# Kernel tuning notes

Measured on AMD Instinct MI355X. Metric: run time of the kernel, lower is better.

Reference implementation:

```python
import jax, jax.numpy as jnp
from jax import lax
import numpy as np

D_MODEL = 2048
BATCH = 4
SEQ = 8192
DEPTH = 4
DEC_BATCH = 8
DEC_SEQ = 32
PAST_LEN = 1024

CHUNK = 64
CONV_DIM = D_MODEL // 4
CONV_WIDTH = 3
ATT_HEAD_DIM = 128
ATT_DIM = D_MODEL // 2
ATT_HEADS = ATT_DIM // ATT_HEAD_DIM
BAND_CHUNKS = 8
BAND_PAST = BAND_CHUNKS * CHUNK
BAND_LEN = BAND_PAST + CHUNK
MAX_REL = 128
ML_HEAD_DIM = 128
ML_DIM = D_MODEL // 4
ML_HEADS = ML_DIM // ML_HEAD_DIM
D_FF = 4 * D_MODEL
EPS = 1e-6
NEG_INF = -1e30
IN_SPLITS = (CONV_DIM, CONV_DIM, CONV_DIM, ATT_DIM, ATT_DIM, ATT_DIM, ML_DIM, ML_DIM, ML_DIM, ML_DIM, ML_HEADS, ML_HEADS)
IN_DIM = sum(IN_SPLITS)


def rmsnorm(x, g):
    xf = x.astype(jnp.float32)
    y = xf * lax.rsqrt(jnp.mean(xf * xf, axis=-1, keepdims=True) + EPS)
    return (y * g.astype(jnp.float32)).astype(x.dtype)


def split_proj(proj):
    idx = [int(i) for i in np.cumsum(IN_SPLITS)[:-1]]
    return jnp.split(proj, idx, axis=-1)


def short_conv(xa, gate_b, gate_c, conv_w, buf):
    u = gate_c * xa
    u_ext = jnp.concatenate([buf.astype(u.dtype), u], axis=1)
    L = u.shape[1]
    y = sum(conv_w[j] * u_ext[:, j:j + L] for j in range(CONV_WIDTH))
    return gate_b * y, u_ext[:, -(CONV_WIDTH - 1):]


def band_attention(q, k, v, q_pos, k_pos, k_valid, rel_bias):
    s = jnp.einsum('bqhd,bkhd->bhqk', q, k).astype(jnp.float32) * (ATT_HEAD_DIM ** -0.5)
    rel = jnp.clip(q_pos[:, None] - k_pos[None, :], -MAX_REL, MAX_REL) + MAX_REL
    s = s + rel_bias.astype(jnp.float32)[:, rel][None]
    s = jnp.where(k_valid[None, None, None, :], s, NEG_INF)
    p = jax.nn.softmax(s, axis=-1)
    return jnp.einsum('bhqk,bkhd->bqhd', p.astype(v.dtype), v)


def prompt_attention(q, k, v, rel_bias):
    B, L = q.shape[0], q.shape[1]
    nc = L // CHUNK
    pad = ((0, 0), (BAND_PAST, 0), (0, 0), (0, 0))
    kp = jnp.pad(k, pad)
    vp = jnp.pad(v, pad)

    def one_chunk(c):
        start = c * CHUNK
        qc = lax.dynamic_slice_in_dim(q, start, CHUNK, axis=1)
        kb = lax.dynamic_slice_in_dim(kp, start, BAND_LEN, axis=1)
        vb = lax.dynamic_slice_in_dim(vp, start, BAND_LEN, axis=1)
        q_pos = start + jnp.arange(CHUNK)
        k_pos = start - BAND_PAST + jnp.arange(BAND_LEN)
        return band_attention(qc, kb, vb, q_pos, k_pos, k_pos >= 0, rel_bias)

    out = lax.map(one_chunk, jnp.arange(nc))
    return out.transpose(1, 0, 2, 3, 4).reshape(B, L, ATT_HEADS, ATT_HEAD_DIM)


def mlstm_chunk(state, q, k, v, log_i, log_f):
    c0, n0, m0 = state
    L = q.shape[2]
    b = jnp.cumsum(log_f, axis=-1)
    causal = jnp.tril(jnp.ones((L, L), dtype=bool))
    d = jnp.where(causal, b[..., :, None] - b[..., None, :] + log_i[..., None, :], -jnp.inf)
    inter = b + m0[..., None]
    m = jnp.maximum(inter, jnp.max(d, axis=-1))
    w_intra = jnp.exp(d - m[..., None])
    w_inter = jnp.exp(inter - m)
    s = jnp.einsum('bhtd,bhsd->bhts', q, k) * w_intra
    num = w_inter[..., None] * jnp.einsum('bhtd,bhde->bhte', q, c0) + jnp.einsum('bhts,bhse->bhte', s, v)
    den = w_inter * jnp.einsum('bhtd,bhd->bht', q, n0) + jnp.sum(s, axis=-1)
    h = num / jnp.maximum(jnp.abs(den), jnp.exp(-m))[..., None]
    b_last = b[..., -1]
    g = b_last[..., None] - b + log_i
    m_new = jnp.maximum(b_last + m0, jnp.max(g, axis=-1))
    w_state = jnp.exp(g - m_new[..., None])
    decay = jnp.exp(b_last + m0 - m_new)
    kw = k * w_state[..., None]
    c_new = decay[..., None, None] * c0 + jnp.einsum('bhsd,bhse->bhde', kw, v)
    n_new = decay[..., None] * n0 + jnp.sum(kw, axis=2)
    return (c_new, n_new, m_new), h


def mlstm_prompt(q, k, v, li, lf):
    B, L = q.shape[0], q.shape[1]
    nc = L // CHUNK

    def to_chunks4(a):
        return a.reshape(B, nc, CHUNK, ML_HEADS, ML_HEAD_DIM).transpose(1, 0, 3, 2, 4)

    def to_chunks3(a):
        return a.reshape(B, nc, CHUNK, ML_HEADS).transpose(1, 0, 3, 2)

    init = (jnp.zeros((B, ML_HEADS, ML_HEAD_DIM, ML_HEAD_DIM), jnp.float32),
            jnp.zeros((B, ML_HEADS, ML_HEAD_DIM), jnp.float32),
            jnp.zeros((B, ML_HEADS), jnp.float32))

    def step(carry, xs):
        return mlstm_chunk(carry, *xs)

    xs = (to_chunks4(q), to_chunks4(k), to_chunks4(v), to_chunks3(li), to_chunks3(lf))
    final, h = lax.scan(step, init, xs)
    h = h.transpose(1, 0, 3, 2, 4).reshape(B, L, ML_HEADS, ML_HEAD_DIM)
    return h, final


def mlstm_sample(q, k, v, li, lf, state):
    st = tuple(a.astype(jnp.float32) for a in state)
    new_state, h = mlstm_chunk(st, q.transpose(0, 2, 1, 3), k.transpose(0, 2, 1, 3), v.transpose(0, 2, 1, 3),
                               li.transpose(0, 2, 1), lf.transpose(0, 2, 1))
    return h.transpose(0, 2, 1, 3), new_state


def trunk_layer(x, conv_buf, past_k, past_v, ml_state, norm_mix_g, w_in, conv_w, q_norm_g, k_norm_g, rel_bias,
                b_igate, b_fgate, mlstm_norm_g, w_out, norm_mlp_g, w_up, w_down):
    B, L, _ = x.shape
    h = rmsnorm(x, norm_mix_g)
    xa, gb, gc, q, k, v, mq, mk, mv, mo, ig, fg = split_proj(h @ w_in)
    ya, conv_new = short_conv(xa, gb, gc, conv_w, conv_buf)
    q = rmsnorm(q.reshape(B, L, ATT_HEADS, ATT_HEAD_DIM), q_norm_g)
    k = rmsnorm(k.reshape(B, L, ATT_HEADS, ATT_HEAD_DIM), k_norm_g)
    v = v.reshape(B, L, ATT_HEADS, ATT_HEAD_DIM)
    if past_k is None:
        att = prompt_attention(q, k, v, rel_bias)
        keep = min(BAND_PAST, L)
        k_rows, v_rows = k[:, L - keep:], v[:, L - keep:]
    else:
        lc = past_k.shape[1]
        kb = jnp.concatenate([past_k.astype(k.dtype), k], axis=1)
        vb = jnp.concatenate([past_v.astype(v.dtype), v], axis=1)
        k_pos = jnp.arange(-lc, L)
        att = band_attention(q, kb, vb, jnp.arange(L), k_pos, jnp.ones((lc + L,), dtype=bool), rel_bias)
        k_rows, v_rows = k, v
    mq = mq.reshape(B, L, ML_HEADS, ML_HEAD_DIM).astype(jnp.float32)
    mk = mk.reshape(B, L, ML_HEADS, ML_HEAD_DIM).astype(jnp.float32) * (ML_HEAD_DIM ** -0.5)
    mv = mv.reshape(B, L, ML_HEADS, ML_HEAD_DIM).astype(jnp.float32)
    li = (ig + b_igate).astype(jnp.float32)
    lf = jax.nn.log_sigmoid((fg + b_fgate).astype(jnp.float32))
    if ml_state is None:
        h_ml, ml_new = mlstm_prompt(mq, mk, mv, li, lf)
    else:
        h_ml, ml_new = mlstm_sample(mq, mk, mv, li, lf, ml_state)
    yc = rmsnorm(h_ml, mlstm_norm_g.reshape(ML_HEADS, ML_HEAD_DIM)).astype(x.dtype)
    yc = yc * jax.nn.sigmoid(mo).reshape(B, L, ML_HEADS, ML_HEAD_DIM)
    mixed = jnp.concatenate([ya, att.reshape(B, L, ATT_DIM), yc.reshape(B, L, ML_DIM)], axis=-1)
    x = x + mixed @ w_out
    h2 = rmsnorm(x, norm_mlp_g)
    x = x + jnp.square(jax.nn.relu(h2 @ w_up)) @ w_down
    return x, conv_new, k_rows, v_rows, ml_new


def setup_inputs(seed: int = 0) -> dict:
    key = jax.random.key(seed)
    ks = jax.random.split(key, 24)

    def nrm(k, shape, scale):
        return jax.random.normal(k, shape, jnp.float32) * scale

    att_rows = min(BAND_PAST, PAST_LEN)
    return {
        "x_prompt": nrm(ks[0], (BATCH, SEQ, D_MODEL), 1.0),
        "x_sample": nrm(ks[1], (DEC_BATCH, DEC_SEQ, D_MODEL), 1.0),
        "cache_att_k": nrm(ks[2], (DEPTH, DEC_BATCH, att_rows, ATT_HEADS, ATT_HEAD_DIM), 1.0),
        "cache_att_v": nrm(ks[3], (DEPTH, DEC_BATCH, att_rows, ATT_HEADS, ATT_HEAD_DIM), 1.0),
        "state_conv": nrm(ks[4], (DEPTH, DEC_BATCH, CONV_WIDTH - 1, CONV_DIM), 1.0),
        "state_mlstm_c": nrm(ks[5], (DEPTH, DEC_BATCH, ML_HEADS, ML_HEAD_DIM, ML_HEAD_DIM), 0.5),
        "state_mlstm_n": nrm(ks[6], (DEPTH, DEC_BATCH, ML_HEADS, ML_HEAD_DIM), 0.5),
        "state_mlstm_m": nrm(ks[7], (DEPTH, DEC_BATCH, ML_HEADS), 1.0),
        "norm_mix_g": 1.0 + nrm(ks[8], (DEPTH, D_MODEL), 0.05),
        "w_in": nrm(ks[9], (DEPTH, D_MODEL, IN_DIM), D_MODEL ** -0.5),
        "conv_w": nrm(ks[10], (DEPTH, CONV_WIDTH, CONV_DIM), CONV_WIDTH ** -0.5),
        "q_norm_g": 1.0 + nrm(ks[11], (DEPTH, ATT_HEAD_DIM), 0.05),
        "k_norm_g": 1.0 + nrm(ks[12], (DEPTH, ATT_HEAD_DIM), 0.05),
        "rel_bias": nrm(ks[13], (DEPTH, ATT_HEADS, 2 * MAX_REL + 1), 0.2),
        "b_igate": nrm(ks[14], (DEPTH, ML_HEADS), 0.1),
        "b_fgate": jnp.linspace(3.0, 6.0, ML_HEADS, dtype=jnp.float32)[None, :] + nrm(ks[15], (DEPTH, ML_HEADS), 0.1),
        "mlstm_norm_g": 1.0 + nrm(ks[16], (DEPTH, ML_DIM), 0.05),
        "w_out": nrm(ks[17], (DEPTH, D_MODEL, D_MODEL), D_MODEL ** -0.5),
        "norm_mlp_g": 1.0 + nrm(ks[18], (DEPTH, D_MODEL), 0.05),
        "w_up": nrm(ks[19], (DEPTH, D_MODEL, D_FF), D_MODEL ** -0.5),
        "w_down": nrm(ks[20], (DEPTH, D_FF, D_MODEL), D_FF ** -0.5),
    }


def reference(x_prompt, x_sample, cache_att_k, cache_att_v, state_conv, state_mlstm_c, state_mlstm_n, state_mlstm_m,
              norm_mix_g, w_in, conv_w, q_norm_g, k_norm_g, rel_bias, b_igate, b_fgate, mlstm_norm_g, w_out,
              norm_mlp_g, w_up, w_down):
    yp, ys = x_prompt, x_sample
    pc, pk, pv, pcc, pn, pm = [], [], [], [], [], []
    sc, sk, sv, scc, sn, sm = [], [], [], [], [], []
    for l in range(DEPTH):
        params = (norm_mix_g[l], w_in[l], conv_w[l], q_norm_g[l], k_norm_g[l], rel_bias[l], b_igate[l], b_fgate[l],
                  mlstm_norm_g[l], w_out[l], norm_mlp_g[l], w_up[l], w_down[l])
        zero_buf = jnp.zeros((yp.shape[0], CONV_WIDTH - 1, CONV_DIM), yp.dtype)
        yp, cb, kr, vr, (c_, n_, m_) = trunk_layer(yp, zero_buf, None, None, None, *params)
        pc.append(cb); pk.append(kr); pv.append(vr); pcc.append(c_); pn.append(n_); pm.append(m_)
        ys, cb, kr, vr, (c_, n_, m_) = trunk_layer(ys, state_conv[l], cache_att_k[l], cache_att_v[l],
                                                   (state_mlstm_c[l], state_mlstm_n[l], state_mlstm_m[l]), *params)
        sc.append(cb); sk.append(kr); sv.append(vr); scc.append(c_); sn.append(n_); sm.append(m_)
    p_conv, p_k, p_v = jnp.stack(pc), jnp.stack(pk), jnp.stack(pv)
    p_c, p_n, p_m = jnp.stack(pcc), jnp.stack(pn), jnp.stack(pm)
    s_conv, s_k, s_v = jnp.stack(sc), jnp.stack(sk), jnp.stack(sv)
    s_c, s_n, s_m = jnp.stack(scc), jnp.stack(sn), jnp.stack(sm)
    return (yp, ys, p_conv, p_k, p_v, p_c, p_n, p_m, s_conv, s_k, s_v, s_c, s_n, s_m)
```

## Files before the change

### kernel.hip

```cpp
#include <hip/hip_runtime.h>
#include <cstdio>
#include <cstdint>

#ifndef MK_PER_PHASE
#define MK_PER_PHASE 0
#endif

#ifndef PH_EN
#define PH_EN 0x3ff
#endif
#ifndef PE_EN
#define PE_EN 0xf
#endif
#ifndef WGM_B
#define WGM_B 4
#endif
#ifndef WGM_F
#define WGM_F 4
#endif
#ifndef WGM_H
#define WGM_H 4
#endif
#ifndef WGM_I
#define WGM_I 4
// ... 801 lines not shown
        MFIN[bh] = m; }
    __syncthreads();
    const unsigned gt = (unsigned)c.vcu * NTHREADS + c.tid, NT = (unsigned)c.G * NTHREADS;
    constexpr unsigned PER = (unsigned)HD * HD + HD;
    for (unsigned i = gt; i < 16u * PER; i += NT) {
        const int bh = (int)(i / PER); const int e = (int)(i % PER); const bool isn = e >= HD * HD; const int en = e - HD * HD;
        const float* src = isn ? NL + (size_t)bh * NGRP * HD + en : CL + (size_t)bh * NGRP * HD * HD + e;
        const size_t sstep = isn ? HD : (size_t)HD * HD;
        float x[NGRP];
#pragma unroll
        for (int g = 0; g < NGRP; ++g) x[g] = src[(size_t)g * sstep];
        float C = 0.f;
#pragma unroll
        for (int g = 0; g < NGRP; ++g) {
            const size_t u = (size_t)bh * NGRP + g;
            if (isn) N0[u * HD + en] = C; else C0[u * HD * HD + e] = (bf16)(cvtpk(C, 0.f) & 0xffffu);
            C = DEC[bh * NGRP + g] * C + WLO[bh * NGRP + g] * x[g];
        }
        const int b = bh >> 2, h = bh & 3;
        if (isn) a.out[O_PN + ((size_t)(l * NB + b) * MH + h) * HD + en] = C;
        else a.out[O_PC + ((size_t)(l * NB + b) * MH + h) * HD * HD + e] = C;
        if (e == 0) a.out[O_PM + (size_t)(l * NB + b) * MH + h] = MFIN[bh];
    }
}

constexpr float ATT_C = 0.088388347648318440f * LOG2E;
constexpr float THR2 = 8.f * LOG2E;
struct DmaMap { unsigned k0, k1, v0, v1; };
__device__ __forceinline__ DmaMap dma_map(int lane, int wave, int LD) {
    DmaMap m; unsigned kk_[2], vv_[2];
#pragma unroll
    for (int i = 0; i < 2; ++i) { const int o = (wave + 8 * i) * 1024 + lane * 16;
        const int row = o >> 8, c16 = ((o >> 4) & 15) ^ (row & 7); kk_[i] = (unsigned)(row * LD + c16 * 8) * 2u;
        const int sub = o >> 9, kk = ((sub >> 2) << 3) | ((o >> 6) & 7), k = (kk & ~0xC) | ((kk & 4) << 1) | ((kk & 8) >> 1), cc = ((sub & 3) << 5) | ((o & 63) >> 1); vv_[i] = (unsigned)(k * LD + cc) * 2u; }
    m.k0 = kk_[0]; m.k1 = kk_[1]; m.v0 = vv_[0]; m.v1 = vv_[1]; return m;
}
__device__ __forceinline__ void glds16s(const void* sbase, unsigned voff, unsigned lds_dst) { unsigned keep;
    asm volatile("s_mov_b32 %0, m0\n\ts_mov_b32 m0, %3\n\ts_nop 0\n\tglobal_load_lds_dwordx4 %1, %2\n\ts_mov_b32 m0, %0" : "=&s"(keep) : "v"(voff), "s"(sbase), "s"(lds_dst) : "memory"); }
__device__ __forceinline__ void dma_fill(LAS unsigned char* lds, int slot, int wave, const bf16* Ta, unsigned a0, unsigned a1, const bf16* Tb, unsigned b0, unsigned b1) {
    const unsigned d = (unsigned)(uintptr_t)lds + (unsigned)(slot * 32768 + wave * 1024);
    glds16s(Ta, a0, d); glds16s(Ta, a1, d + 8192u); glds16s(Tb, b0, d + 16384u); glds16s(Tb, b1, d + 24576u);
}
#define RING_WAIT_BAR(N) do { asm volatile("s_waitcnt vmcnt(" #N ") lgkmcnt(0)" ::: "memory"); __builtin_amdgcn_s_barrier(); asm volatile("" ::: "memory"); } while (0)

__device__ __forceinline__ float fma_s(float a, float b, float c) { float d; asm("v_fma_f32 %0, %1, %2, %3" : "=v"(d) : "v"(a), "v"(b), "v"(c)); return d; }
__device__ __forceinline__ float add_s(float a, float b) { float d; asm("v_add_f32 %0, %1, %2" : "=v"(d) : "v"(a), "v"(b)); return d; }
#define ATT_SCORE_SOFTMAX(j, slotk)                                                                                                           \
    {   const int K_lds = ldsb + (slotk) * 16384;                                                                                              \
        f32x16 p0, p1; qkt(p0, p1, K_lds, qr, r32, hi);                                                                                       \
        STEP_FILL();                                                             \
        const int Rl = R0 + r32 - 64 * (j);                                                                                                   \
        const int relmin = R0 - 64 * (j) - 63;                                                                                                \
        if (relmin >= 128) { const float bc = BR[0];                                                                                           \
            _Pragma("unroll") for (int r = 0; r < 16; ++r) { p0[r] = fma_s(p0[r], ATT_C, bc); p1[r] = fma_s(p1[r], ATT_C, bc); }                \
        } else {                                                                                                                               \
            const LAS float* bp = BR + (64 + 128 - Rl + 4 * hi);                                                                               \
            _Pragma("unroll") for (int r = 0; r < 16; ++r) { p0[r] = fma_s(p0[r], ATT_C, bp[(r & 3) + 8 * (r >> 2)]); p1[r] = fma_s(p1[r], ATT_C, bp[32 + (r & 3) + 8 * (r >> 2)]); } \
        }                                                                                                                                      \
        const int nvalid = kend - 64 * (j);                                                                                                    \
        if (nvalid < 64) { asm volatile("" ::: "memory");                           \
            _Pragma("unroll") for (int r = 0; r < 16; ++r) { const int kk = crow(r, hi); if (kk >= nvalid) p0[r] = -1e30f; if (kk + 32 >= nvalid) p1[r] = -1e30f; } \
        }                                                                                                                                      \
        float pmax = p0[0];                                                                                                                    \
        _Pragma("unroll") for (int r = 1; r < 16; ++r) pmax = fmaxf(pmax, p0[r]);                                                              \
        _Pragma("unroll") for (int r = 0; r < 16; ++r) pmax = fmaxf(pmax, p1[r]);                                                              \
        pmax = half_swap_max(pmax);                                                                                                            \
        if (!__all(pmax - m_reg <= THR2)) {                                                                                                    \
            const float mn = fmaxf(m_reg, pmax); const float alpha = __builtin_amdgcn_exp2f(m_reg - mn); m_reg = mn;                           \
            l_reg *= alpha;                                                                                                                    \
            if (hi == 0) al_l[r32] = alpha; asm volatile("s_waitcnt lgkmcnt(0)" ::: "memory");                                               \
            _Pragma("unroll") for (int r = 0; r < 16; ++r) { const float al = al_l[crow(r, hi)];                                               \
                _Pragma("unroll") for (int d = 0; d < 4; ++d) o[d][r] *= al; }                                                                 \
        }                                                                                                                                      \
        float ps = 0.f;                                                                                                                        \
        _Pragma("unroll") for (int r = 0; r < 16; ++r) { p0[r] = __builtin_amdgcn_exp2f(p0[r] - m_reg); p1[r] = __builtin_amdgcn_exp2f(p1[r] - m_reg); ps = add_s(ps, add_s(p0[r], p1[r])); } \
        l_reg += half_swap_add(ps);                                                                                                            \
        PK4(p0, 0, pa0); PK4(p0, 8, pa1); PK4(p1, 0, pa2); PK4(p1, 8, pa3);                                                                    \
    }
__device__ __forceinline__ void attn_unit(const Ctx& c, const bf16* __restrict__ Qb, int LDQ, int qrow, const bf16* __restrict__ Kh, const bf16* __restrict__ Vh, int LDK, int NT, int alo, int ahi, int kend,
                                          int R0  , const float* __restrict__ bias_g, bf16* __restrict__ Ob, int LDO, bool do_store, const float* __restrict__ qgain = nullptr, int rot = 0) {
    int tid = c.tid; asm volatile("" : "+v"(tid));
    const int wid = c.wave, lane = tid & 63, r32 = lane & 31, hi = lane >> 5;
    const int ldsb = (int)(uintptr_t)c.lds;
    constexpr int VRING = 49152;
    LAS float* wsf = (LAS float*)(c.lds + 114688) + wid * 64; LAS float* li_l = wsf; LAS float* al_l = wsf + 32;
    LAS float* BR = (LAS float*)(c.lds + SCR_OFF);
    asm volatile("s_waitcnt lgkmcnt(0)" ::: "memory"); __builtin_amdgcn_s_barrier(); asm volatile("" ::: "memory");
    const DmaMap dm = dma_map(lane, wid, LDK);
    const size_t tile_step = (size_t)64 * LDK;
    const unsigned dbase = (unsigned)ldsb + (unsigned)wid * 1024u;
#define ATT_FILL(kt_, vt_, sk_, sv_) do { const unsigned dk_ = dbase + (unsigned)(sk_) * 16384u, dv_ = dbase + VRING + (unsigned)(sv_) * 16384u; \
        glds16s(kt_, dm.k0, dk_); glds16s(kt_, dm.k1, dk_ + 8192u); glds16s(vt_, dm.v0, dv_); glds16s(vt_, dm.v1, dv_ + 8192u); } while (0)
#define TIDX(s_) ((s_) + rot - (((s_) + rot) >= NT ? NT : 0))
    { const int t0_ = TIDX(0), t1_ = TIDX(1);
      ATT_FILL(Kh + t0_ * tile_step, Vh + t0_ * tile_step, 0, 0);
      ATT_FILL(Kh + t1_ * tile_step, Vh + t1_ * tile_step, 1, 1); }
    if (tid < 321) { const int i = tid - 64; BR[tid] = bias_g[256 - (i < 0 ? 0 : i)] * LOG2E; }
    float m_reg = -1e30f, l_reg = 0.f; f32x16 o[4] = {f32x16{}, f32x16{}, f32x16{}, f32x16{}}; bf16x8 qr[8];
    { const bf16* Qw = Qb + (size_t)(qrow + r32) * LDQ + hi * 8;
#pragma unroll
      for (int d0 = 0; d0 < 8; ++d0) qr[d0] = *(const bf16x8*)(Qw + d0 * 16); }
    if (qgain) {
        float f[8][8]; float ss = 0.f;
#pragma unroll
        for (int d0 = 0; d0 < 8; ++d0) { const u32x4 w = *reinterpret_cast<const u32x4*>(&qr[d0]);
            f[d0][0] = bflo(w.x); f[d0][1] = bfhi(w.x); f[d0][2] = bflo(w.y); f[d0][3] = bfhi(w.y); f[d0][4] = bflo(w.z); f[d0][5] = bfhi(w.z); f[d0][6] = bflo(w.w); f[d0][7] = bfhi(w.w);
#pragma unroll
            for (int i = 0; i < 8; ++i) ss += f[d0][i] * f[d0][i]; }
        ss = half_swap_add(ss);
        const float rq = fast_rsqrt(ss * (1.f / HD) + EPS);
#pragma unroll
        for (int d0 = 0; d0 < 8; ++d0) { const f32x4 g0 = *(const f32x4*)(qgain + d0 * 16 + hi * 8), g1 = *(const f32x4*)(qgain + d0 * 16 + hi * 8 + 4);
            u32x4 s; s.x = cvtpk(f[d0][0] * rq * g0[0], f[d0][1] * rq * g0[1]); s.y = cvtpk(f[d0][2] * rq * g0[2], f[d0][3] * rq * g0[3]);
            s.z = cvtpk(f[d0][4] * rq * g1[0], f[d0][5] * rq * g1[1]); s.w = cvtpk(f[d0][6] * rq * g1[2], f[d0][7] * rq * g1[3]);
            qr[d0] = *reinterpret_cast<bf16x8*>(&s); }
    }
#pragma unroll
    for (int d0 = 0; d0 < 8; ++d0) { u32x4 w = *reinterpret_cast<u32x4*>(&qr[d0]); asm volatile("" : "+v"(w)); qr[d0] = *reinterpret_cast<bf16x8*>(&w); }
    asm volatile("" ::: "memory");
    const bool skew = wid >= 4;
    bf16x8 pa0 = bf16x8{}, pa1 = bf16x8{}, pa2 = bf16x8{}, pa3 = bf16x8{};
    int sk = 0, sv = 0;
    bool pact = false;
    for (int j = 0; j < NT; ++j) {
        if (j + 1 < NT) RING_WAIT_BAR(4); else RING_WAIT_BAR(0);
#define STEP_FILL() do { if (j + 2 < NT) { const int fk = sk >= 1 ? sk - 1 : 2, fv = sv >= 2 ? sv - 2 : sv + 2; const int tf = TIDX(j + 2); ATT_FILL(Kh + tf * tile_step, Vh + tf * tile_step, fk, fv); } } while (0)
        const int jt = TIDX(j);
        const bool act = (jt >= alo && jt <= ahi);
        if (skew && pact) { const int svp = sv >= 1 ? sv - 1 : 3; pv_d0(o, ldsb + VRING + svp * 16384 + v_rd_base(lane), pa0, pa1, pa2, pa3); }
        pact = act;
        if (act) { ATT_SCORE_SOFTMAX(jt, sk); } else STEP_FILL();
        if (!skew && act) pv_d0(o, ldsb + VRING + sv * 16384 + v_rd_base(lane), pa0, pa1, pa2, pa3);
        sk = sk == 2 ? 0 : sk + 1; sv = (sv + 1) & 3;
    }
    if (skew && pact) { const int svp = sv >= 1 ? sv - 1 : 3; pv_d0(o, ldsb + VRING + svp * 16384 + v_rd_base(lane), pa0, pa1, pa2, pa3); }
#undef STEP_FILL
#undef TIDX
#undef ATT_FILL
    if (hi == 0) li_l[r32] = l_reg;
    RING_WAIT_BAR(0);
    const int ost = ldsb + wid * 8192;
#pragma unroll
    for (int r = 0; r < 16; ++r) { const int orow = crow(r, hi); const float rl = __builtin_amdgcn_rcpf(li_l[orow]);
#pragma unroll
        for (int d0 = 0; d0 < 4; ++d0) *(LAS bf16*)(uintptr_t)(unsigned)(ost + orow * 256 + (d0 * 32 + r32) * 2) = (bf16)(cvtpk(o[d0][r] * rl, 0.f) & 0xffffu); }
    asm volatile("s_waitcnt lgkmcnt(0)" ::: "memory");
    if (do_store) {
#pragma unroll
        for (int i = 0; i < 8; ++i) { const int ch = i * 64 + lane, row = ch >> 4, c16 = ch & 15;
            const u32x4 w = *(const LAS u32x4*)(uintptr_t)(unsigned)(ost + row * 256 + c16 * 16);
            *(u32x4*)(Ob + (size_t)(qrow + row) * LDO + c16 * 8) = w; }
    }
}
#undef ATT_SCORE_SOFTMAX

__device__ __forceinline__ void m3_unit(const Args& a, const Ctx& c, int l, int unit) {
    const int g = unit & 31, bh = unit >> 5, b = bh >> 2, h = bh & 3;
    const bf16* PROJ = (const bf16*)(a.ws + WS_BIG); bf16* MIX = (bf16*)(a.ws + WS_H);
    const float* GATE = (const float*)(a.ws + WS_GATE);
    int tid = c.tid; asm volatile("" : "+v"(tid));
    const int wid = c.wave, lane = tid & 63, r32 = lane & 31, hi = lane >> 5;
    LAS float* scr = (LAS float*)(c.lds + SCR_OFF);
    LAS float* A_S = scr;
    LAS float* M_T = scr + 256;
    LAS float* B_T = scr + 512;
    LAS float* N0L = scr + 768;
    LAS float* TOT = scr + 896;
    const int ldsb = (int)(uintptr_t)c.lds;
    LAS float* wsf = (LAS float*)(c.lds + 98304) + wid * 64;
    const int row0 = b * SEQ + g * 256;
    const float m0 = ((const float*)(a.ws + WS_MSC))[(size_t)unit * 4 + 2];
    asm volatile("s_waitcnt vmcnt(0) lgkmcnt(0)" ::: "memory"); __builtin_amdgcn_s_barrier(); asm volatile("" ::: "memory");
    const DmaMap dm = dma_map(lane, wid, NPROJ); const DmaMap dc = dma_map(lane, wid, HD);
    const bf16* kt = PROJ + (size_t)row0 * NPROJ + C_MK + h * HD; const bf16* vt = PROJ + (size_t)row0 * NPROJ + C_MV + h * HD;
    const bf16* C0 = (const bf16*)(a.ws + WS_C0) + (size_t)unit * HD * HD;
    const size_t tile_step = (size_t)64 * NPROJ;
    dma_fill(c.lds, 0, wid, kt, dm.k0, dm.k1, vt, dm.v0, dm.v1);
    dma_fill(c.lds, 1, wid, kt + tile_step, dm.k0, dm.k1, vt + tile_step, dm.v0, dm.v1);
    float li = 0.f, lf = 0.f;
    if (tid < 256) { li = GATE[(size_t)(row0 + tid) * 8 + h]; lf = GATE[(size_t)(row0 + tid) * 8 + 4 + h]; }
    if (tid < 128) N0L[tid] = ((const float*)(a.ws + WS_N0))[(size_t)unit * HD + tid];
    const float bc = scan256_sum(lf, tid, lane, wid, TOT);
    const float as = li - bc;
    const float cm = scan256_max(tid < 256 ? as : -3.0e38f, tid, lane, wid, TOT);
    if (tid < 256) { A_S[tid] = as; M_T[tid] = fmaxf(m0, cm); B_T[tid] = bc; }
    bf16x8 qr[8];
    const int trow = wid * 32 + r32;
    { const bf16* Qw = PROJ + (size_t)(row0 + trow) * NPROJ + C_MQ + h * HD + hi * 8;
#pragma unroll
      for (int d0 = 0; d0 < 8; ++d0) qr[d0] = *(const bf16x8*)(Qw + d0 * 16); }
    __syncthreads();
    const float Mt = M_T[trow];
    f32x16 o[4] = {f32x16{}, f32x16{}, f32x16{}, f32x16{}};
    float rowsum = 0.f, qn = 0.f;
    const float winter = fast_exp(m0 - Mt);
    const int ci = wid >> 1;
    int slot = 0;
#pragma unroll 1
    for (int j = 0; j < 4; ++j) {
        RING_WAIT_BAR(4);
        { const int fs = slot >= 1 ? slot - 1 : 2;
          if (j + 2 < 4) dma_fill(c.lds, fs, wid, kt + (size_t)(j + 2) * tile_step, dm.k0, dm.k1, vt + (size_t)(j + 2) * tile_step, dm.v0, dm.v1);
          else if (j == 2) dma_fill(c.lds, fs, wid, C0, dc.v0, dc.v1, C0 + 64 * HD, dc.v0, dc.v1); }
        const int S_lds = ldsb + slot * 32768;
        int r32l = r32; asm volatile("" : "+v"(r32l));
        if (j <= ci) {
            f32x16 p0, p1; qkt(p0, p1, S_lds, qr, r32l, hi);
#pragma unroll
            for (int r = 0; r < 16; ++r) { const int s0 = 64 * j + crow(r, hi), s1 = s0 + 32;
                const float w0 = (s0 <= trow) ? fast_exp(A_S[s0] - Mt) * 0.08838834764831845f : 0.f, w1 = (s1 <= trow) ? fast_exp(A_S[s1] - Mt) * 0.08838834764831845f : 0.f;
                p0[r] *= w0; p1[r] *= w1; rowsum += p0[r] + p1[r]; }
            bf16x8 pa0, pa1, pa2, pa3;
            PK4(p0, 0, pa0); PK4(p0, 8, pa1); PK4(p1, 0, pa2); PK4(p1, 8, pa3);
            pv_d0(o, S_lds + 16384 + v_rd_base(lane), pa0, pa1, pa2, pa3);
        }
        slot = slot == 2 ? 0 : slot + 1;
    }
    RING_WAIT_BAR(0);
    {
        const int S_lds = ldsb + slot * 32768;
#pragma unroll
        for (int hf = 0; hf < 2; ++hf) {
            bf16x8 qs[4];
#pragma unroll
            for (int dd = 0; dd < 4; ++dd) { const int d0 = hf * 4 + dd; const u32x4 w = *reinterpret_cast<const u32x4*>(&qr[d0]);
                float f[8] = {bflo(w.x), bfhi(w.x), bflo(w.y), bfhi(w.y), bflo(w.z), bfhi(w.z), bflo(w.w), bfhi(w.w)};
#pragma unroll
                for (int i = 0; i < 8; ++i) qn += f[i] * N0L[d0 * 16 + hi * 8 + i];
                u32x4 s; s.x = cvtpk(f[0] * winter, f[1] * winter); s.y = cvtpk(f[2] * winter, f[3] * winter); s.z = cvtpk(f[4] * winter, f[5] * winter); s.w = cvtpk(f[6] * winter, f[7] * winter);
                qs[dd] = *reinterpret_cast<bf16x8*>(&s); }
            pv_d0(o, S_lds + hf * 16384 + v_rd_base(lane), qs[0], qs[1], qs[2], qs[3]);
        }
    }
    rowsum = half_swap_add(rowsum);
    qn = half_swap_add(qn);
    const float den = winter * qn + rowsum;
    const float dfl = fast_exp(-(B_T[trow] + Mt));
    const float inv = 1.0f / fmaxf(fabsf(den), dfl);
    if (hi == 0) wsf[r32] = inv;
    asm volatile("s_waitcnt lgkmcnt(0)" ::: "memory");
#pragma unroll
    for (int r = 0; r < 16; ++r) { const float sc_ = wsf[crow(r, hi)];
#pragma unroll
        for (int d0 = 0; d0 < 4; ++d0) o[d0][r] *= sc_; }
    RING_WAIT_BAR(0);
    const int hst = ldsb + wid * 16384;
    { int le = lane; asm volatile("" : "+v"(le)); const int r32e = le & 31, hie = le >> 5;
#pragma unroll
    for (int r = 0; r < 16; ++r)
#pragma unroll
        for (int d0 = 0; d0 < 4; ++d0) *(LAS float*)(uintptr_t)(unsigned)(hst + crow(r, hie) * 512 + (d0 * 32 + r32e) * 4) = o[d0][r]; }
    asm volatile("s_waitcnt lgkmcnt(0)" ::: "memory");
    const float* gn = a.mlstm_norm_g + (size_t)l * 512 + h * HD;
    int le = lane; asm volatile("" : "+v"(le));
    u32x4 mo8[8];
#pragma unroll
    for (int i = 0; i < 8; ++i) { const int ch = i * 64 + le, row = ch >> 4, col = (ch & 15) * 8; mo8[i] = *(const u32x4*)(PROJ + (size_t)(row0 + wid * 32 + row) * NPROJ + C_MO + h * HD + col); }
#pragma unroll
    for (int i = 0; i < 8; ++i) { const int ch = i * 64 + le, row = ch >> 4, col = (ch & 15) * 8;
        const f32x4 a0 = *(const LAS f32x4*)(uintptr_t)(unsigned)(hst + row * 512 + col * 4), a1 = *(const LAS f32x4*)(uintptr_t)(unsigned)(hst + row * 512 + col * 4 + 16);
        float ss = (a0.x * a0.x + a0.y * a0.y) + (a0.z * a0.z + a0.w * a0.w) + (a1.x * a1.x + a1.y * a1.y) + (a1.z * a1.z + a1.w * a1.w);
        ss += shx(ss, 1, le); ss += shx(ss, 2, le); ss += shx(ss, 4, le); ss += shx(ss, 8, le);
        const float rstd = fast_rsqrt(ss * (1.f / HD) + EPS);
        const int orow = row0 + wid * 32 + row;
        const u32x4 mo = mo8[i];
        const f32x4 g0 = *(const f32x4*)(gn + col), g1 = *(const f32x4*)(gn + col + 4);
        float y[8] = {a0.x * g0.x, a0.y * g0.y, a0.z * g0.z, a0.w * g0.w, a1.x * g1.x, a1.y * g1.y, a1.z * g1.z, a1.w * g1.w};
        const float mf[8] = {bflo(mo.x), bfhi(mo.x), bflo(mo.y), bfhi(mo.y), bflo(mo.z), bfhi(mo.z), bflo(mo.w), bfhi(mo.w)};
#pragma unroll
        for (int k = 0; k < 8; ++k) y[k] = y[k] * rstd * (1.0f / (1.0f + fast_exp(-mf[k])));
        u32x4 w; w.x = cvtpk(y[0], y[1]); w.y = cvtpk(y[2], y[3]); w.z = cvtpk(y[4], y[5]); w.w = cvtpk(y[6], y[7]);
        *(u32x4*)(MIX + (size_t)orow * D + 1536 + h * HD + col) = w; }
}

__device__ __forceinline__ void ms_unit(const Args& a, const Ctx& c, int l, int unit) {
    const int b = unit >> 2, h = unit & 3; int tid = c.tid; asm volatile("" : "+v"(tid));
    const int lane = tid & 63, wid = c.wave;
    const bf16* PROJ = (const bf16*)(a.ws + WS_BIG); bf16* MIX = (bf16*)(a.ws + WS_H);
    const float* GATE = (const float*)(a.ws + WS_GATE);
    constexpr int P = 132;
    LAS float* Q = (LAS float*)c.lds;
    LAS float* Kk = Q + 32 * P;
    LAS float* V = Kk + 32 * P;
    LAS float* HB = V + 32 * P;
    LAS float* S = HB + 32 * P;
    LAS float* N0 = S + 32 * 33;
    LAS float* A_S = N0 + 128;
    LAS float* M_T = A_S + 32;
    LAS float* B_T = M_T + 32;
    LAS float* WST = B_T + 32;
    LAS float* DEN = WST + 32;
    LAS float* WIN = DEN + 32;
    LAS float* SC = WIN + 32;
    const int row0 = MP + b * SSEQ;
    const size_t sidx = (size_t)(l * SBATCH + b) * MH + h;
    const float* C0 = a.state_c + sidx * HD * HD;
    __syncthreads();
    for (int i = tid; i < 1536; i += NTHREADS) { const int which = i >> 9, r = (i >> 4) & 31, c8 = (i & 15) * 8;
        const u32x4 w = *(const u32x4*)(PROJ + (size_t)(row0 + r) * NPROJ + (which == 0 ? C_MQ : which == 1 ? C_MK : C_MV) + h * HD + c8);
        const float sc = which == 1 ? 0.08838834764831845f : 1.0f;
        LAS float* dst = (which == 0 ? Q : which == 1 ? Kk : V) + r * P + c8;
        *(LAS f32x4*)dst = (f32x4){bflo(w.x) * sc, bfhi(w.x) * sc, bflo(w.y) * sc, bfhi(w.y) * sc};
        *(LAS f32x4*)(dst + 4) = (f32x4){bflo(w.z) * sc, bfhi(w.z) * sc, bflo(w.w) * sc, bfhi(w.w) * sc}; }
    if (tid < 128) N0[tid] = a.state_n[sidx * HD + tid];
    if (wid == 0) {
        const int t = lane & 31; const float m0 = a.state_m[sidx];
        const float li = GATE[(size_t)(row0 + t) * 8 + h], lf = GATE[(size_t)(row0 + t) * 8 + 4 + h];
        float bc = lf;
#pragma unroll
        for (int o = 1; o < 32; o <<= 1) { const float x = shup(bc, o, lane); if ((lane & 31) >= o) bc += x; }
        const float as = li - bc; float cm = as;
#pragma unroll
        for (int o = 1; o < 32; o <<= 1) { const float x = shup(cm, o, lane); if ((lane & 31) >= o) cm = fmaxf(cm, x); }
        const float blast = __int_as_float(__builtin_amdgcn_ds_bpermute(31 << 2, __float_as_int(bc))), amax = __int_as_float(__builtin_amdgcn_ds_bpermute(31 << 2, __float_as_int(cm)));
        const float Mt = fmaxf(m0, cm), mnew = fmaxf(blast + m0, blast + amax);
        if (lane < 32) { A_S[t] = as; B_T[t] = bc; M_T[t] = Mt; WST[t] = fast_exp(blast + as - mnew); WIN[t] = fast_exp(m0 - Mt); }
        if (lane == 0) { SC[0] = m0; SC[1] = blast; SC[2] = mnew; SC[3] = fast_exp(blast + m0 - mnew); }
    }
    __syncthreads();
    for (int i = tid; i < 1024; i += NTHREADS) { const int t = i >> 5, s = i & 31; float d = 0.f;
        if (s <= t) {
#pragma unroll 8
            for (int k = 0; k < 128; k += 4) { const f32x4 q4 = *(const LAS f32x4*)(Q + t * P + k), k4 = *(const LAS f32x4*)(Kk + s * P + k); d += (q4.x * k4.x + q4.y * k4.y) + (q4.z * k4.z + q4.w * k4.w); }
            d *= fast_exp(A_S[s] - M_T[t]); }
        S[t * 33 + s] = d; }
    __syncthreads();
    if (tid < 32) { const int t = tid; float qn = 0.f, rs = 0.f;
        for (int k = 0; k < 128; ++k) qn += Q[t * P + k] * N0[k];
        for (int s = 0; s < 32; ++s) rs += S[t * 33 + s];
        const float den = WIN[t] * qn + rs; DEN[t] = 1.0f / fmaxf(fabsf(den), fast_exp(-(B_T[t] + M_T[t]))); }
    const int e = tid & 127, tg = tid >> 7;
    { float acc[8];
#pragma unroll
      for (int i = 0; i < 8; ++i) acc[i] = 0.f;
      for (int d0 = 0; d0 < 128; d0 += 16) { float cv[16];
#pragma unroll
          for (int j = 0; j < 16; ++j) cv[j] = C0[(size_t)(d0 + j) * HD + e];
#pragma unroll
          for (int j = 0; j < 16; j += 4)
#pragma unroll
              for (int i = 0; i < 8; ++i) { const f32x4 q4 = *(const LAS f32x4*)(Q + (tg * 8 + i) * P + d0 + j); acc[i] += (q4.x * cv[j] + q4.y * cv[j + 1]) + (q4.z * cv[j + 2] + q4.w * cv[j + 3]); } }
      __syncthreads();
#pragma unroll
      for (int i = 0; i < 8; ++i) { const int t = tg * 8 + i; float v = acc[i] * WIN[t];
          for (int s = 0; s <= t; ++s) v += S[t * 33 + s] * V[s * P + e];
          HB[t * P + e] = v * DEN[t]; } }
    __syncthreads();
    { const int t = tid >> 4, e0 = (tid & 15) * 8; float ss = 0.f;
      const f32x4 h0 = *(const LAS f32x4*)(HB + t * P + e0), h1 = *(const LAS f32x4*)(HB + t * P + e0 + 4);
      ss = (h0.x * h0.x + h0.y * h0.y) + (h0.z * h0.z + h0.w * h0.w) + (h1.x * h1.x + h1.y * h1.y) + (h1.z * h1.z + h1.w * h1.w);
      ss += shx(ss, 1, lane); ss += shx(ss, 2, lane); ss += shx(ss, 4, lane); ss += shx(ss, 8, lane);
      const float rstd = fast_rsqrt(ss * (1.f / HD) + EPS);
      const u32x4 mo = *(const u32x4*)(PROJ + (size_t)(row0 + t) * NPROJ + C_MO + h * HD + e0);
      const float* gn = a.mlstm_norm_g + (size_t)l * 512 + h * HD + e0;
      const f32x4 g0 = *(const f32x4*)gn, g1 = *(const f32x4*)(gn + 4);
      float y[8] = {h0.x * g0.x, h0.y * g0.y, h0.z * g0.z, h0.w * g0.w, h1.x * g1.x, h1.y * g1.y, h1.z * g1.z, h1.w * g1.w};
      const float mf[8] = {bflo(mo.x), bfhi(mo.x), bflo(mo.y), bfhi(mo.y), bflo(mo.z), bfhi(mo.z), bflo(mo.w), bfhi(mo.w)};
#pragma unroll
      for (int k = 0; k < 8; ++k) y[k] = y[k] * rstd * (1.0f / (1.0f + fast_exp(-mf[k])));
      u32x4 w; w.x = cvtpk(y[0], y[1]); w.y = cvtpk(y[2], y[3]); w.z = cvtpk(y[4], y[5]); w.w = cvtpk(y[6], y[7]);
      *(u32x4*)(MIX + (size_t)(row0 + t) * D + 1536 + h * HD + e0) = w; }
    { const float decay = SC[3]; const int dg = tg * 32; float acc[32];
#pragma unroll
      for (int i = 0; i < 32; ++i) acc[i] = C0[(size_t)(dg + i) * HD + e] * decay;
      for (int s = 0; s < 32; ++s) { const float vv = V[s * P + e] * WST[s];
#pragma unroll
          for (int i = 0; i < 32; i += 4) { const f32x4 k4 = *(const LAS f32x4*)(Kk + s * P + dg + i); acc[i] += k4.x * vv; acc[i + 1] += k4.y * vv; acc[i + 2] += k4.z * vv; acc[i + 3] += k4.w * vv; } }
      float* oc = a.out + O_SC + sidx * HD * HD;
#pragma unroll
      for (int i = 0; i < 32; ++i) oc[(size_t)(dg + i) * HD + e] = acc[i];
      if (tid < 128) { float v = decay * N0[tid]; for (int s = 0; s < 32; ++s) v += WST[s] * Kk[s * P + tid]; a.out[O_SN + sidx * HD + tid] = v; }
      if (tid == 0) a.out[O_SM + sidx] = SC[2]; }
}

__device__ __forceinline__ void phase_e(const Args& a, const Ctx& c_in0, int l) {
    const Ctx c = relaunder(c_in0);
    const bf16* PROJ = (const bf16*)(a.ws + WS_BIG); bf16* MIX = (bf16*)(a.ws + WS_H);
    constexpr int NATT = NB * NH * 32;
#if (PE_EN & 1)
    for (int u = c.vcu; u < NATT; u += c.G) {
        const int gq = u & 31, bhh = u >> 5, b = bhh >> 3, h = bhh & 7;
        const int c0 = 4 * gq, jstart = c0 >= 8 ? 0 : 8 - c0, NT = 12 - jstart, ci = c.wave >> 1;
        const int krow0 = b * SEQ + (c0 - 8 + jstart) * 64;
        const int alo = ci - jstart, ahi = ci + 8 - jstart;
        const int R0 = (ci + 8 - jstart) * 64 + (c.wave & 1) * 32;
        attn_unit(c, PROJ + (size_t)(b * SEQ + c0 * 64) * NPROJ + C_Q + h * HD, NPROJ, c.wave * 32, PROJ + (size_t)krow0 * NPROJ + C_K + h * HD, PROJ + (size_t)krow0 * NPROJ + C_V + h * HD, NPROJ,
                  NT, alo < 0 ? 0 : alo, ahi, NT * 64, R0, a.rel_bias + (size_t)(l * NH + h) * 257, MIX + (size_t)(b * SEQ + c0 * 64) * D + 512 + h * HD, D, true, nullptr,
                  gq >= 2 ? (8 * gq + 8) % 12 : 0);
    }
#endif
#if (PE_EN & 4)
    for (int u = c.vcu; u < 16 * NGRP; u += c.G) m3_unit(a, c, l, u);
#endif
}
__device__ __forceinline__ void sample_kv_prep(const Args& a, const Ctx& c, int l, int b, int h) {
    int tid = c.tid; asm volatile("" : "+v"(tid));
    const int lane = tid & 63, row = tid >> 4, c8 = (tid & 15) * 8;
    const bf16* PROJ = (const bf16*)(a.ws + WS_BIG);
    bf16* SK = (bf16*)(a.ws + WS_SK + (size_t)(l & 1) * SKV_IMG); bf16* SV = (bf16*)(a.ws + WS_SV + (size_t)(l & 1) * SKV_IMG);
    const size_t ro = (size_t)(MP + b * SSEQ + row) * NPROJ + h * HD + c8;
    const u32x4 kq = *(const u32x4*)(PROJ + ro + C_K), vq = *(const u32x4*)(PROJ + ro + C_V);
    float x[8] = {bflo(kq.x), bfhi(kq.x), bflo(kq.y), bfhi(kq.y), bflo(kq.z), bfhi(kq.z), bflo(kq.w), bfhi(kq.w)};
    float ss = 0.f;
#pragma unroll
    for (int i = 0; i < 8; ++i) ss += x[i] * x[i];
    ss += shx(ss, 1, lane); ss += shx(ss, 2, lane); ss += shx(ss, 4, lane); ss += shx(ss, 8, lane);
    const float rk = fast_rsqrt(ss * (1.f / HD) + EPS);
    const float* gk = a.k_norm_g + l * HD + c8; const f32x4 g0 = *(const f32x4*)gk, g1 = *(const f32x4*)(gk + 4);
    x[0] *= rk * g0[0]; x[1] *= rk * g0[1]; x[2] *= rk * g0[2]; x[3] *= rk * g0[3]; x[4] *= rk * g1[0]; x[5] *= rk * g1[1]; x[6] *= rk * g1[2]; x[7] *= rk * g1[3];
    u32x4 o; o.x = cvtpk(x[0], x[1]); o.y = cvtpk(x[2], x[3]); o.z = cvtpk(x[4], x[5]); o.w = cvtpk(x[6], x[7]);
    const size_t io = ((size_t)b * SKV_ROWS + 512 + row) * 1024 + h * HD + c8;
    *(u32x4*)(SK + io) = o; *(u32x4*)(SV + io) = vq;
    const size_t oo = ((size_t)(l * SBATCH + b) * SSEQ + row) * 1024 + h * HD + c8;
    float* ok = a.out + O_SK + oo; float* ov = a.out + O_SV + oo;
    *(f32x4*)ok = (f32x4){x[0], x[1], x[2], x[3]}; *(f32x4*)(ok + 4) = (f32x4){x[4], x[5], x[6], x[7]};
    *(f32x4*)ov = (f32x4){bflo(vq.x), bfhi(vq.x), bflo(vq.y), bfhi(vq.y)}; *(f32x4*)(ov + 4) = (f32x4){bflo(vq.z), bfhi(vq.z), bflo(vq.w), bfhi(vq.w)};
    asm volatile("s_waitcnt vmcnt(0)" ::: "memory"); __syncthreads();
}
__device__ __forceinline__ void sample_mixers(const Args& a, const Ctx& c, int l) {
    const bf16* PROJ = (const bf16*)(a.ws + WS_BIG); bf16* MIX = (bf16*)(a.ws + WS_H);
#if (PE_EN & 2)
    for (int su = c.vcu; su < SBATCH * NH; su += c.G) {
        const int b = su >> 3, h = su & 7;
        sample_kv_prep(a, c, l, b, h);
        const bf16* SK = (const bf16*)(a.ws + WS_SK + (size_t)(l & 1) * SKV_IMG) + (size_t)b * SKV_ROWS * 1024 + h * HD; const bf16* SV = (const bf16*)(a.ws + WS_SV + (size_t)(l & 1) * SKV_IMG) + (size_t)b * SKV_ROWS * 1024 + h * HD;
        attn_unit(c, PROJ + (size_t)(MP + b * SSEQ) * NPROJ + C_Q + h * HD, NPROJ, 0, SK, SV, 1024, 9, 0, 8, 544, 512, a.rel_bias + (size_t)(l * NH + h) * 257,
                  MIX + (size_t)(MP + b * SSEQ) * D + 512 + h * HD, D, c.wave == 0, a.q_norm_g + l * HD);
    }
#endif
#if (PE_EN & 8)
    for (int u = c.vcu - SBATCH * NH; u >= 0 && u < SBATCH * MH; u += c.G) ms_unit(a, c, l, u);
#endif
    __syncthreads();
}
typedef const __attribute__((address_space(4))) Args* KArgP;
#if defined(__HIP_DEVICE_COMPILE__)
__device__ __forceinline__ Args get_args() { KArgP p = (KArgP)__builtin_amdgcn_kernarg_segment_ptr(); asm volatile("" : "+s"(p)); return *p; }
#else
__device__ Args get_args();
#endif
__global__ void __launch_bounds__(NTHREADS, 2) fwd(Args args) {
    extern __shared__ __attribute__((aligned(16))) unsigned char lds_raw[];
    Ctx c; c.lds = (LAS unsigned char*)lds_raw; c.wave = __builtin_amdgcn_readfirstlane((int)threadIdx.x >> 6); c.tid = hw_tid(c.wave); c.lane = c.tid & 63;
    c.G = gridDim.x; { const int bx = blockIdx.x; c.vcu = (c.G % 8 == 0) ? (bx % 8) * (c.G / 8) + bx / 8 : bx; }
    volatile LAS unsigned* MISC = (volatile LAS unsigned*)(c.lds + MISC_OFF);
    { const int t0 = hw_tid(c.wave); if (t0 < 16) MISC[t0] = 0u; }
    __syncthreads();
    unsigned* barw = (unsigned*)(get_args().ws + WS_CTL) + 4096;
    XcdBarrier bar; bar.bar = barw; bar.x = 0; bar.st = nullptr;
    const int lo = args.ph_lo, hi = args.ph_hi;
    const bool multi = (hi - lo) > 1;
    if (multi) bar = xcd_barrier_post(barw, MISC + 8, hw_tid(c.wave) == 0);
#define IN(k) (lo <= (k) && (k) < hi)
#define SEAM(k) do { if (IN(k) && IN((k) + 1)) xcd_barrier(bar.bar, bar.x, bar.st, c.wave); } while (0)
    for (int l = 0; l < DEPTH; ++l) {
        const int pb = l * NPH_LAYER;
        if (IN(pb + 0)) {
#if (PH_EN >> 1) & 1
            { const Args A_ = get_args(); phase_norm<true>(A_, c, l); }
#if (PH_DUP >> 1) & 1
            { __syncthreads(); const Args A_ = get_args(); phase_norm<true>(A_, c, l); }
#endif
#endif
 __syncthreads(); SEAM(pb + 0); }
        if (IN(pb + 1)) {
            const Args A_ = get_args(); bf16* H = (bf16*)(A_.ws + WS_H); bf16* BIG = (bf16*)(A_.ws + WS_BIG);
            bf16* XBp = (bf16*)(A_.ws + WS_XB); const float* RS = (const float*)(A_.ws + WS_RSTD);
            pg8::Gemm g{XBp, (const bf16*)(A_.ws + WS_WIN), MP, NPROJ, D}; pg8::StaticOrder S; S.init(MP, NPROJ, c.G, (int)blockIdx.x, WGM_B);
            pg8::EpiProj E{BIG, NPROJ, A_.q_norm_g + l * HD, A_.k_norm_g + l * HD, (LAS float*)(c.lds + SCR_OFF), RS};

#if (PH_EN >> 2) & 1
            for (int rep_ = 0, nrep_ = ((PH_DUP >> 2) & 1) ? A_.rep : 1; rep_ < nrep_; ++rep_) pg8::gemm_phase<pg8::EpiProj, pg8::StaticOrder, true, true>(c.lds, g, S, E, c.wave);
            { SEpiBf16 SE{BIG + (size_t)MP * NPROJ, NPROJ, 0, RS + MP}; sample_gemm(c.lds, c.wave, c.vcu, c.G, XBp + (size_t)MP * D, g.Bt, NPROJ, D, SE); }
#endif

            SEAM(pb + 1);
        }
        if (IN(pb + 2)) {
#if (PH_EN >> 3) & 1
            { const Args A_ = get_args(); phase_c<true>(A_, c, l); }
#if (PH_DUP >> 3) & 1
            { __syncthreads(); const Args A_ = get_args(); phase_c<false>(A_, c, l); }
#endif
#endif
 SEAM(pb + 2); }
        if (IN(pb + 3)) {
#if (PH_EN >> 4) & 1
            { const Args A_ = get_args(); phase_d(A_, c, l); }
            { const Args A_ = get_args(); if (l + 1 < DEPTH) build_kv_image(A_, c.vcu, c.G, hw_tid(c.wave), l + 1); }
#if (PH_DUP >> 4) & 1
            { __syncthreads(); const Args A_ = get_args(); phase_d(A_, c, l); }
#endif
#endif
 SEAM(pb + 3); }
        if (IN(pb + 4)) {
#if (PH_EN >> 5) & 1
            { const Args A_ = get_args(); phase_e(A_, c, l); }
#if (PH_DUP >> 5) & 1
            { __syncthreads(); const Args A_ = get_args(); phase_e(A_, c, l); }
#endif
#endif
 __syncthreads(); SEAM(pb + 4); }
        if (IN(pb + 5)) {
            const Args A_ = get_args(); bf16* H = (bf16*)(A_.ws + WS_H);
            pg8::Gemm g{H, (const bf16*)(A_.ws + WS_WOUT), MP, D, D}; pg8::StaticOrder S; S.init(MP, D, c.G, (int)blockIdx.x, WGM_F);
            pg8::EpiResAdd E{(bf16*)(A_.ws + WS_XB), A_.out, D, false};

#if (PH_EN >> 6) & 1
            pg8::gemm_phase<pg8::EpiResAdd, pg8::StaticOrder, true, true>(c.lds, g, S, E, c.wave);
            { SEpiResAdd SE{(bf16*)(A_.ws + WS_XB) + (size_t)MP * D, A_.out + (size_t)MP * D, D, false}; sample_gemm(c.lds, c.wave, c.vcu, c.G, H + (size_t)MP * D, g.Bt, D, D, SE); }
#if (PH_DUP >> 6) & 1
            { pg8::EpiBf16<0> E2{(bf16*)(A_.ws + WS_BIG), D, nullptr, (LAS float*)(c.lds + SCR_OFF)}; pg8::gemm_phase<pg8::EpiBf16<0>, pg8::StaticOrder, true, true>(c.lds, g, S, E2, c.wave); }
#endif
#endif

            SEAM(pb + 5);
        }
        if (IN(pb + 6)) {
#if (PH_EN >> 7) & 1
            { const Args A_ = get_args(); phase_norm<false>(A_, c, l); }
#if (PH_DUP >> 7) & 1
            { __syncthreads(); const Args A_ = get_args(); phase_norm<false>(A_, c, l); }
#endif
#endif
 SEAM(pb + 6); }
        if (IN(pb + 7)) {
            const Args A_ = get_args(); bf16* H = (bf16*)(A_.ws + WS_H); bf16* BIG = (bf16*)(A_.ws + WS_BIG);
            bf16* XBp = (bf16*)(A_.ws + WS_XB); const float* RS = (const float*)(A_.ws + WS_RSTD);
            pg8::Gemm g{XBp, (const bf16*)(A_.ws + WS_WUP), MP, FF, D}; pg8::StaticOrder S; S.init(MP, FF, c.G, (int)blockIdx.x, WGM_H);
            pg8::EpiBf16<1> E{BIG, FF, RS, (LAS float*)(c.lds + SCR_OFF)};

#if (PH_EN >> 8) & 1
// ... 54 lines not shown
```

Before: 13.12 ms.

## Stream attention units per workgroup with cross-unit K/V prefetch

Adds a persistent attention path used when the grid size is a multiple of 256. Each workgroup keeps its (chunk, head) and walks across batches, prefetching the first K/V tiles of the next unit during the tail of the current one. It also preloads the next Q into registers and writes the output in two halves through a reused V-ring slot. This is meant to hide per-unit pipeline fill latency and barriers, at the cost of more complex ring-slot indexing and extra register pressure.

```diff
diff --git a/kernel.hip b/kernel.hip
--- a/kernel.hip
+++ b/kernel.hip
@@ -977,6 +977,93 @@
             *(u32x4*)(Ob + (size_t)(qrow + row) * LDO + c16 * 8) = w; }
     }
 }
+__device__ __forceinline__ void attn_stream(const Args& a, const Ctx& c, int l) {
+    constexpr int NATT = NB * NH * 32;
+    if (c.vcu >= NATT) return;
+    int tid = c.tid; asm volatile("" : "+v"(tid));
+    const int wid = c.wave, lane = tid & 63, r32 = lane & 31, hi = lane >> 5;
+    const int ldsb = (int)(uintptr_t)c.lds;
+    constexpr int VRING = 49152;
+    LAS float* wsf = (LAS float*)(c.lds + 114688) + wid * 64; LAS float* li_l = wsf; LAS float* al_l = wsf + 32;
+    LAS float* BR = (LAS float*)(c.lds + SCR_OFF);
+    const bf16* PROJ = (const bf16*)(a.ws + WS_BIG); bf16* MIX = (bf16*)(a.ws + WS_H);
+    const int gq = c.vcu & 31, h = (c.vcu >> 5) & 7, b0 = c.vcu >> 8, db = c.G >> 8, nun = (NB - b0 + db - 1) / db;
+    const int c0 = 4 * gq, jstart = c0 >= 8 ? 0 : 8 - c0, NT = 12 - jstart, ci = wid >> 1;
+    const int alo = ci - jstart < 0 ? 0 : ci - jstart, ahi = ci + 8 - jstart, kend = NT * 64;
+    const int R0 = (ci + 8 - jstart) * 64 + (wid & 1) * 32, rot = gq >= 2 ? (8 * gq + 8) % 12 : 0, qrow = wid * 32;
+    const float* bias_g = a.rel_bias + (size_t)(l * NH + h) * 257;
+    constexpr int LDK = NPROJ, LDO = D;
+    asm volatile("s_waitcnt lgkmcnt(0)" ::: "memory"); __builtin_amdgcn_s_barrier(); asm volatile("" ::: "memory");
+    const DmaMap dm = dma_map(lane, wid, LDK);
+    const size_t tile_step = (size_t)64 * LDK;
+    const unsigned dbase = (unsigned)ldsb + (unsigned)wid * 1024u;
+#define ATT_FILL(kt_, vt_, sk_, sv_) do { const unsigned dk_ = dbase + (unsigned)(sk_) * 16384u, dv_ = dbase + VRING + (unsigned)(sv_) * 16384u; \
+        glds16s(kt_, dm.k0, dk_); glds16s(kt_, dm.k1, dk_ + 8192u); glds16s(vt_, dm.v0, dv_); glds16s(vt_, dm.v1, dv_ + 8192u); } while (0)
+#define TIDX(s_) ((s_) + rot - (((s_) + rot) >= NT ? NT : 0))
+    const bf16* Qb = PROJ + (size_t)(b0 * SEQ + c0 * 64) * NPROJ + C_Q + h * HD;
+    const bf16* Kh = PROJ + (size_t)(b0 * SEQ + (c0 - 8 + jstart) * 64) * NPROJ + C_K + h * HD;
+    const bf16* Vh = PROJ + (size_t)(b0 * SEQ + (c0 - 8 + jstart) * 64) * NPROJ + C_V + h * HD;
+    bf16* Ob = MIX + (size_t)(b0 * SEQ + c0 * 64) * D + 512 + h * HD;
+    const size_t dproj = (size_t)db * SEQ * NPROJ, dmix = (size_t)db * SEQ * D;
+    { const int t0_ = TIDX(0), t1_ = TIDX(1);
+      ATT_FILL(Kh + t0_ * tile_step, Vh + t0_ * tile_step, 0, 0);
+      ATT_FILL(Kh + t1_ * tile_step, Vh + t1_ * tile_step, 1, 1); }
+    if (tid < 321) { const int i = tid - 64; BR[tid] = bias_g[256 - (i < 0 ? 0 : i)] * LOG2E; }
+    bf16x8 qr[8];
+    { const bf16* Qw = Qb + (size_t)(qrow + r32) * NPROJ + hi * 8;
+#pragma unroll
+      for (int d0 = 0; d0 < 8; ++d0) qr[d0] = *(const bf16x8*)(Qw + d0 * 16); }
+    const bool skew = wid >= 4;
+    int sk = 0, sv = 0;
+#pragma unroll 1
+    for (int ui = 0; ui < nun; ++ui) {
+        const bool has_next = ui + 1 < nun;
+        const bf16* Khn = Kh + dproj; const bf16* Vhn = Vh + dproj;
+#pragma unroll
+        for (int d0 = 0; d0 < 8; ++d0) { u32x4 w = *reinterpret_cast<u32x4*>(&qr[d0]); asm volatile("" : "+v"(w)); qr[d0] = *reinterpret_cast<bf16x8*>(&w); }
+        asm volatile("" ::: "memory");
+        float m_reg = -1e30f, l_reg = 0.f; f32x16 o[4] = {f32x16{}, f32x16{}, f32x16{}, f32x16{}};
+        bf16x8 pa0 = bf16x8{}, pa1 = bf16x8{}, pa2 = bf16x8{}, pa3 = bf16x8{};
+        bool pact = false;
+        for (int j = 0; j < NT; ++j) {
+            if (j + 1 < NT || has_next) RING_WAIT_BAR(4); else RING_WAIT_BAR(0);
+#define STEP_FILL() do { const int fk = sk >= 1 ? sk - 1 : 2, fv = sv >= 2 ? sv - 2 : sv + 2;                                                                  \
+                if (j + 2 < NT) { const int tf = TIDX(j + 2); ATT_FILL(Kh + tf * tile_step, Vh + tf * tile_step, fk, fv); }                                         \
+                else if (has_next) { const int tf = TIDX(j + 2 - NT); ATT_FILL(Khn + tf * tile_step, Vhn + tf * tile_step, fk, fv); } } while (0)
+            const int jt = TIDX(j);
+            const bool act = (jt >= alo && jt <= ahi);
+            if (skew && pact) { const int svp = sv >= 1 ? sv - 1 : 3; pv_d0(o, ldsb + VRING + svp * 16384 + v_rd_base(lane), pa0, pa1, pa2, pa3); }
+            pact = act;
+            if (act) { ATT_SCORE_SOFTMAX(jt, sk); } else STEP_FILL();
+            if (!skew && act) pv_d0(o, ldsb + VRING + sv * 16384 + v_rd_base(lane), pa0, pa1, pa2, pa3);
+            sk = sk == 2 ? 0 : sk + 1; sv = (sv + 1) & 3;
+        }
+        if (skew && pact) { const int svp = sv >= 1 ? sv - 1 : 3; pv_d0(o, ldsb + VRING + svp * 16384 + v_rd_base(lane), pa0, pa1, pa2, pa3); }
+#undef STEP_FILL
+        if (has_next) { const bf16* Qw = Qb + dproj + (size_t)(qrow + r32) * NPROJ + hi * 8;
+#pragma unroll
+            for (int d0 = 0; d0 < 8; ++d0) qr[d0] = *(const bf16x8*)(Qw + d0 * 16); }
+        if (hi == 0) li_l[r32] = l_reg;
+        asm volatile("s_waitcnt lgkmcnt(0)" ::: "memory"); __builtin_amdgcn_s_barrier(); asm volatile("" ::: "memory");
+        const int ost = ldsb + VRING + (((wid < 4 ? sv + 2 : sv + 3) & 3) * 16384) + (wid & 3) * 4096;
+#pragma unroll
+        for (int hf = 0; hf < 2; ++hf) {
+#pragma unroll
+            for (int r = 0; r < 16; ++r) { const int orow = crow(r, hi); const float rl = __builtin_amdgcn_rcpf(li_l[orow]);
+#pragma unroll
+                for (int dd = 0; dd < 2; ++dd) *(LAS bf16*)(uintptr_t)(unsigned)(ost + orow * 128 + (dd * 32 + r32) * 2) = (bf16)(cvtpk(o[2 * hf + dd][r] * rl, 0.f) & 0xffffu); }
+            asm volatile("s_waitcnt lgkmcnt(0)" ::: "memory");
+#pragma unroll
+            for (int i = 0; i < 4; ++i) { const int ch = i * 64 + lane, row = ch >> 3, c16 = ch & 7;
+                const u32x4 w = *(const LAS u32x4*)(uintptr_t)(unsigned)(ost + row * 128 + c16 * 16);
+                *(u32x4*)(Ob + (size_t)(qrow + row) * LDO + hf * 64 + c16 * 8) = w; }
+            asm volatile("s_waitcnt lgkmcnt(0)" ::: "memory");
+        }
+        Qb += dproj; Kh += dproj; Vh += dproj; Ob += dmix;
+    }
+#undef TIDX
+#undef ATT_FILL
+}
 #undef ATT_SCORE_SOFTMAX
 
 __device__ __forceinline__ void m3_unit(const Args& a, const Ctx& c, int l, int unit) {
@@ -1203,6 +1290,8 @@
     const bf16* PROJ = (const bf16*)(a.ws + WS_BIG); bf16* MIX = (bf16*)(a.ws + WS_H);
     constexpr int NATT = NB * NH * 32;
 #if (PE_EN & 1)
+    if ((c.G & 255) == 0) attn_stream(a, c, l);
+    else
     for (int u = c.vcu; u < NATT; u += c.G) {
         const int gq = u & 31, bhh = u >> 5, b = bhh >> 3, h = bhh & 7;
         const int c0 = 4 * gq, jstart = c0 >= 8 ? 0 : 8 - c0, NT = 12 - jstart, ci = c.wave >> 1;
```

After: 13.11 ms. Within noise of the previous version (-0.1%).
